# Optimization experiments

Hardware: AMD Instinct MI355X
Metric: run time of the kernel (lower is better)

The kernel has to match this reference:

```python
"""Hybrid bidirectional encoder trunk: DEPTH layers, each with two parallel token mixers
(windowed GQA with sink logits, differential attention) merged by per-channel sigmoid
gates, followed by a gated MLP with a centred depthwise convolution.

Inputs:  x (BATCH, SEQ, D_MODEL) float32 plus per-layer parameters stacked on a leading
         DEPTH axis and one T5 relative-position bias table (N_BUCKETS, HA + HB) shared by
         all layers.
Output:  (BATCH, SEQ, D_MODEL)
"""
import math
import jax, jax.numpy as jnp
from jax import lax
import numpy as np

D_MODEL = 1024
BATCH = 8
SEQ = 2048
DEPTH = 4

HEAD_DIM = 64
HA = 8
KV_A = 2
G_A = HA // KV_A
HB = 4
WA = HA * HEAD_DIM
WB = HB * 2 * HEAD_DIM
WINDOW = 128
BLK = 128
QBLK = 128
N_BUCKETS = 32
MAX_DIST = 128
D_FF = 2816
CONV_WIDTH = 3
EPS = 1e-6
QA_W, KA_W, VA_W = WA, KV_A * HEAD_DIM, KV_A * HEAD_DIM
QB_W, KB_W, VB_W = HB * 2 * HEAD_DIM, HB * 2 * HEAD_DIM, HB * 2 * HEAD_DIM
IN_W = QA_W + KA_W + VA_W + QB_W + KB_W + VB_W


def rms_norm(x, g):
    xf = x.astype(jnp.float32)
    y = xf * lax.rsqrt(jnp.mean(xf * xf, axis=-1, keepdims=True) + EPS)
    return (y * g.astype(jnp.float32)).astype(x.dtype)


def t5_bucket(rel):
    """Bidirectional T5 bucket of relative position rel = key_pos - query_pos (int32)."""
    half = N_BUCKETS // 2
    max_exact = half // 2
    ret = jnp.where(rel > 0, half, 0)
    n = jnp.abs(rel)
    nf = jnp.maximum(n, 1).astype(jnp.float32)
    large = max_exact + (jnp.log(nf / max_exact) / math.log(MAX_DIST / max_exact)
                         * (half - max_exact)).astype(jnp.int32)
    large = jnp.minimum(large, half - 1)
    return ret + jnp.where(n < max_exact, n, large)


def windowed_gqa(q, k, v, sink, bias_tab):
    """q (B,S,HA,hd), k/v (B,S,KV_A,hd), sink (HA,), bias_tab (N_BUCKETS,HA) -> (B,S,WA)."""
    B, S = q.shape[0], q.shape[1]
    nb = S // BLK
    qb = q.reshape(B, nb, BLK, KV_A, G_A, HEAD_DIM)

    def band(t):
        tp = jnp.pad(t, ((0, 0), (BLK, BLK), (0, 0), (0, 0))).reshape(B, nb + 2, BLK, KV_A, HEAD_DIM)
        return jnp.concatenate([tp[:, :-2], tp[:, 1:-1], tp[:, 2:]], axis=2)

    kw, vw = band(k), band(v)
    s = jnp.einsum('bnqkgd,bnskd->bnkgqs', qb, kw).astype(jnp.float32) * (HEAD_DIM ** -0.5)
    rel = jnp.arange(3 * BLK)[None, :] - BLK - jnp.arange(BLK)[:, None]
    kpos = (jnp.arange(nb)[:, None] - 1) * BLK + jnp.arange(3 * BLK)[None, :]
    valid = (jnp.abs(rel) <= WINDOW)[None] & ((kpos >= 0) & (kpos < S))[:, None, :]
    bias = bias_tab[t5_bucket(rel)].astype(jnp.float32).transpose(2, 0, 1)
    s = s + bias.reshape(KV_A, G_A, BLK, 3 * BLK)
    s = jnp.where(valid[None, :, None, None], s, -jnp.inf)
    sink_col = jnp.broadcast_to(sink.astype(jnp.float32).reshape(1, 1, KV_A, G_A, 1, 1),
                                s.shape[:-1] + (1,))
    p = jax.nn.softmax(jnp.concatenate([s, sink_col], axis=-1), axis=-1)[..., :-1]
    o = jnp.einsum('bnkgqs,bnskd->bnqkgd', p.astype(v.dtype), vw)
    return o.reshape(B, S, WA)


def diff_attention(q, k, v, lam, lam_init, subln_g, bias_tab):
    """q/k (B,S,HB,2,hd), v (B,S,HB,2hd), lam scalar, bias_tab (N_BUCKETS,HB) -> (B,S,WB)."""
    B, S = q.shape[0], q.shape[1]
    nb = S // QBLK
    qblocks = q.reshape(B, nb, QBLK, HB, 2, HEAD_DIM).transpose(1, 0, 2, 3, 4, 5)
    kpos = jnp.arange(S)

    def one_block(args):
        qb, i = args
        qpos = i * QBLK + jnp.arange(QBLK)
        bias = bias_tab[t5_bucket(kpos[None, :] - qpos[:, None])].astype(jnp.float32)
        bias = bias.transpose(2, 0, 1)
        s = jnp.einsum('bqhcd,bkhcd->bhcqk', qb, k).astype(jnp.float32) * (HEAD_DIM ** -0.5)
        p = jax.nn.softmax(s + bias[None, :, None], axis=-1)
        a = p[:, :, 0] - lam * p[:, :, 1]
        return jnp.einsum('bhqk,bkhe->bqhe', a.astype(v.dtype), v)

    o = lax.map(one_block, (qblocks, jnp.arange(nb)))
    o = o.transpose(1, 0, 2, 3, 4).reshape(B, S, HB, 2 * HEAD_DIM)
    o = rms_norm(o, subln_g) * (1.0 - lam_init)
    return o.reshape(B, S, WB)


def dwconv_centred(u, w, b):
    """u (B,S,C), w (CONV_WIDTH,C), b (C,): centred depthwise conv over positions."""
    S = u.shape[1]
    pad = CONV_WIDTH // 2
    up = jnp.pad(u, ((0, 0), (pad, pad), (0, 0)))
    out = b
    for j in range(CONV_WIDTH):
        out = out + up[:, j:j + S] * w[j]
    return out


def setup_inputs(seed: int = 0) -> dict:
    key = jax.random.key(seed)
    ks = jax.random.split(key, 24)
    f32 = jnp.float32
    nrm = lambda k, shape, s: jax.random.normal(k, shape, f32) * s
    L, D = DEPTH, D_MODEL
    return {
        "x": nrm(ks[0], (BATCH, SEQ, D), 1.0),
        "ln1_g": 1.0 + nrm(ks[1], (L, D), 0.02),
        "w_in": nrm(ks[2], (L, D, IN_W), D ** -0.5),
        "qn_a": 1.0 + nrm(ks[3], (L, HEAD_DIM), 0.02),
        "kn_a": 1.0 + nrm(ks[4], (L, HEAD_DIM), 0.02),
        "sink": nrm(ks[5], (L, HA), 0.5),
        "qn_b": 1.0 + nrm(ks[6], (L, HEAD_DIM), 0.02),
        "kn_b": 1.0 + nrm(ks[7], (L, HEAD_DIM), 0.02),
        "lam_q1": nrm(ks[8], (L, HEAD_DIM), 0.1),
        "lam_k1": nrm(ks[9], (L, HEAD_DIM), 0.1),
        "lam_q2": nrm(ks[10], (L, HEAD_DIM), 0.1),
        "lam_k2": nrm(ks[11], (L, HEAD_DIM), 0.1),
        "subln_g": 1.0 + nrm(ks[12], (L, 2 * HEAD_DIM), 0.02),
        "rel_bias": nrm(ks[13], (N_BUCKETS, HA + HB), 0.5),
        "w_gate": nrm(ks[14], (L, D, 2 * D), D ** -0.5),
        "b_gate": nrm(ks[15], (L, 2 * D), 0.02),
        "w_a_proj": nrm(ks[16], (L, WA, D), WA ** -0.5),
        "w_b_proj": nrm(ks[17], (L, WB, D), WB ** -0.5),
        "w_o": nrm(ks[18], (L, D, D), D ** -0.5),
        "ln2_g": 1.0 + nrm(ks[19], (L, D), 0.02),
        "w_up": nrm(ks[20], (L, D, 2 * D_FF), D ** -0.5),
        "conv_w": nrm(ks[21], (L, CONV_WIDTH, 2 * D_FF), CONV_WIDTH ** -0.5),
        "conv_b": nrm(ks[22], (L, 2 * D_FF), 0.02),
        "w_down": nrm(ks[23], (L, D_FF, D), D_FF ** -0.5),
    }


def reference(x, ln1_g, w_in, qn_a, kn_a, sink, qn_b, kn_b, lam_q1, lam_k1, lam_q2, lam_k2,
              subln_g, rel_bias, w_gate, b_gate, w_a_proj, w_b_proj, w_o, ln2_g, w_up,
              conv_w, conv_b, w_down):
    B, S, D = x.shape
    bias_a, bias_b = rel_bias[:, :HA], rel_bias[:, HA:]
    cuts = np.cumsum([QA_W, KA_W, VA_W, QB_W, KB_W]).tolist()
    for l in range(DEPTH):
        h = rms_norm(x, ln1_g[l])
        z = h @ w_in[l]
        zqa, zka, zva, zqb, zkb, zvb = jnp.split(z, cuts, axis=-1)
        q_a = rms_norm(zqa.reshape(B, S, HA, HEAD_DIM), qn_a[l])
        k_a = rms_norm(zka.reshape(B, S, KV_A, HEAD_DIM), kn_a[l])
        v_a = zva.reshape(B, S, KV_A, HEAD_DIM)
        o_a = windowed_gqa(q_a, k_a, v_a, sink[l], bias_a)
        q_b = rms_norm(zqb.reshape(B, S, HB, 2, HEAD_DIM), qn_b[l])
        k_b = rms_norm(zkb.reshape(B, S, HB, 2, HEAD_DIM), kn_b[l])
        v_b = zvb.reshape(B, S, HB, 2 * HEAD_DIM)
        lam_init = 0.8 - 0.6 * math.exp(-0.3 * l)
        lam = (jnp.exp(jnp.sum(lam_q1[l].astype(jnp.float32) * lam_k1[l].astype(jnp.float32)))
               - jnp.exp(jnp.sum(lam_q2[l].astype(jnp.float32) * lam_k2[l].astype(jnp.float32)))
               + lam_init)
        o_b = diff_attention(q_b, k_b, v_b, lam, lam_init, subln_g[l], bias_b)
        gates = jax.nn.sigmoid(h @ w_gate[l] + b_gate[l])
        g_a, g_b = gates[..., :D], gates[..., D:]
        mix = g_a * (o_a @ w_a_proj[l]) + g_b * (o_b @ w_b_proj[l])
        x = x + mix @ w_o[l]
        h2 = rms_norm(x, ln2_g[l])
        u = dwconv_centred(h2 @ w_up[l], conv_w[l], conv_b[l])
        val, gate = u[..., :D_FF], u[..., D_FF:]
        x = x + (jax.nn.silu(gate) * val) @ w_down[l]
    return x
```

## Files before the change

### kernel.hip

```cpp
#include <hip/hip_runtime.h>
#include <cstdio>
#include <cstdint>
#include <cmath>
#define MK_EDUP 0

namespace nv {
typedef unsigned short bf16;
constexpr int D = 1024, B = 8, S = 2048, T = B * S, L = 4;
constexpr int HA = 8, KVA = 2, HB = 4, HD = 64;
constexpr int INW = 2304, GW = 2048, ZG = INW + GW;
constexpr int FF = 2816, FF2 = 2 * FF;
constexpr int C_QA = 0, C_KA = 512, C_VA = 640, C_QB = 768, C_KB = 1280, C_VB = 1792, C_G = 2304;
constexpr float EPS = 1e-6f;
constexpr float LOG2E = 1.4426950408889634f;
constexpr float C2 = 0.125f * LOG2E;

__device__ __forceinline__ float bf2f(bf16 v) { return __uint_as_float(((unsigned)v) << 16); }
__device__ __forceinline__ bf16 f2bf(float f) { unsigned u = __float_as_uint(f); return (bf16)((u + 0x7fffu + ((u >> 16) & 1u)) >> 16); }
__device__ __forceinline__ float ldf(const float* p) { return *p; }
__device__ __forceinline__ float ldf(const bf16* p) { return bf2f(*p); }

__device__ __forceinline__ int t5_bucket(int rel) {
    const int n = rel < 0 ? -rel : rel; int v;
    if (n < 8) v = n; else if (n < 12) v = 8; else if (n < 16) v = 9; else if (n < 23) v = 10; else if (n < 32) v = 11;
// ... 548 lines not shown
            kp_[i_] += 64 * ZG; vp_[i_] += 64 * ZG; } } while (0)
#define ATT_SB() __builtin_amdgcn_sched_barrier(0)
    float mhat[2] = {0.f, 0.f}, lsum[2] = {0.f, 0.f};
    f32x4 o[2][NDVB];
#pragma unroll
    for (int qb = 0; qb < 2; ++qb)
#pragma unroll
        for (int d = 0; d < NDVB; ++d) o[qb][d] = (f32x4){0.f, 0.f, 0.f, 0.f};
    const int kfo = (ISB ? map * 8192 : 0) + c16 * 128 + ((g ^ (c16 & 7)) * 16);
    const int vq = (lane & 15) >> 2, vsw = ISB ? (4 * (g & 1) + vq) : (2 * (g & 1) + (vq >> 1));
    const int vfo = VOFF + (4 * g + vq) * VROW + (lane & 3) * 8;
    u32x4 pw[2][2];
    const float cfar_r = ISB ? lut[256 + 128] : 0.f, cfar_l = ISB ? lut[256 - 128] : 0.f;
#define ATT_QK(P, t, so) do { const int kb_ = (t) * 64; float cf_ = 0.f; \
        if (ISB) { if (kb_ - qrow0 - 31 >= 91) cf_ = cfar_r; else if (kb_ + 63 - qrow0 <= -91) cf_ = cfar_l; } \
        const float c0_ = cf_ - mhat[0], c1_ = cf_ - mhat[1]; const f32x4 ci0_ = (f32x4){c0_, c0_, c0_, c0_}, ci1_ = (f32x4){c1_, c1_, c1_, c1_}; \
        ALAS const unsigned char* kp = lds + (so) + kfo; \
        _Pragma("unroll") for (int kb = 0; kb < 4; ++kb) { \
            const bf16x8 k0_ = *(ALAS const bf16x8*)(kp + kb * 2048), k1_ = *(ALAS const bf16x8*)((ALAS const unsigned char*)((unsigned)(size_t)kp ^ 64u) + kb * 2048); \
            P[0][kb] = __builtin_amdgcn_mfma_f32_16x16x32_bf16(k0_, qr[0][0], ci0_, 0, 0, 0); P[1][kb] = __builtin_amdgcn_mfma_f32_16x16x32_bf16(k0_, qr[1][0], ci1_, 0, 0, 0); \
            P[0][kb] = __builtin_amdgcn_mfma_f32_16x16x32_bf16(k1_, qr[0][1], P[0][kb], 0, 0, 0); P[1][kb] = __builtin_amdgcn_mfma_f32_16x16x32_bf16(k1_, qr[1][1], P[1][kb], 0, 0, 0); } } while (0)
#define ATT_DECIDE(P, t, first) do { const int kb_ = (t) * 64; \
        if (!ISB || !((kb_ - qrow0 - 31 >= 91) || (kb_ + 63 - qrow0 <= -91))) { \
            ALAS const float* lp = lut + (kb_ - (qrow0 + c16) + 256 + 4 * g); \
            _Pragma("unroll") for (int qb = 0; qb < 2; ++qb) { float lv_[16]; \
                _Pragma("unroll") for (int kb = 0; kb < 4; ++kb) _Pragma("unroll") for (int r = 0; r < 4; ++r) lv_[4 * kb + r] = lp[16 * kb - 16 * qb + r]; \
                _Pragma("unroll") for (int kb = 0; kb < 4; ++kb) _Pragma("unroll") for (int r = 0; r < 4; ++r) P[qb][kb][r] += lv_[4 * kb + r]; } } \
        float rm0_ = MX3(MX3(P[0][0][0], P[0][0][1], P[0][0][2]), P[0][0][3], P[0][1][0]), rm1_ = MX3(MX3(P[1][0][0], P[1][0][1], P[1][0][2]), P[1][0][3], P[1][1][0]); \
        rm0_ = MX3(MX3(rm0_, P[0][1][1], P[0][1][2]), P[0][1][3], P[0][2][0]); rm1_ = MX3(MX3(rm1_, P[1][1][1], P[1][1][2]), P[1][1][3], P[1][2][0]); \
        rm0_ = MX3(MX3(rm0_, P[0][2][1], P[0][2][2]), P[0][2][3], P[0][3][0]); rm1_ = MX3(MX3(rm1_, P[1][2][1], P[1][2][2]), P[1][2][3], P[1][3][0]); \
        rm0_ = MX3(MX3(rm0_, P[0][3][1], P[0][3][2]), P[0][3][3], rm0_); rm1_ = MX3(MX3(rm1_, P[1][3][1], P[1][3][2]), P[1][3][3], rm1_); \
        if ((first) || __any(__builtin_fmaxf(rm0_, rm1_) > THR)) { \
            const float f0_ = g4_max(rm0_), f1_ = g4_max(rm1_); \
            const float dl0 = (first) ? f0_ : __builtin_fmaxf(f0_, 0.f), dl1 = (first) ? f1_ : __builtin_fmaxf(f1_, 0.f); \
            mhat[0] += dl0; mhat[1] += dl1; \
            _Pragma("unroll") for (int kb = 0; kb < 4; ++kb) { P[0][kb] -= dl0; P[1][kb] -= dl1; } \
            if (!(first)) { const float s0_ = __builtin_amdgcn_exp2f(-dl0), s1_ = __builtin_amdgcn_exp2f(-dl1); lsum[0] *= s0_; lsum[1] *= s1_; \
                _Pragma("unroll") for (int d = 0; d < NDVB; ++d) { o[0][d] *= s0_; o[1][d] *= s1_; } } } } while (0)
#define ATT_FINISH(P) do { \
        _Pragma("unroll") for (int qb = 0; qb < 2; ++qb) { float sa_ = 0.f; \
            _Pragma("unroll") for (int kb = 0; kb < 4; ++kb) _Pragma("unroll") for (int r = 0; r < 4; ++r) { P[qb][kb][r] = __builtin_amdgcn_exp2f(P[qb][kb][r]); sa_ += P[qb][kb][r]; } \
            lsum[qb] += sa_; \
            _Pragma("unroll") for (int s_ = 0; s_ < 2; ++s_) pw[qb][s_] = (u32x4){cvtpk(P[qb][2 * s_][0], P[qb][2 * s_][1]), cvtpk(P[qb][2 * s_][2], P[qb][2 * s_][3]), cvtpk(P[qb][2 * s_ + 1][0], P[qb][2 * s_ + 1][1]), cvtpk(P[qb][2 * s_ + 1][2], P[qb][2 * s_ + 1][3])}; } } while (0)
#define ATT_LDV2(dst, s_, d0_) do { _Pragma("unroll") for (int dd = 0; dd < 2; ++dd) { ALAS const unsigned char* a_ = vp + (s_) * 32 * VROW + ((((d0_) + dd) ^ vsw) * 32); dst[2 * dd] = vtr(a_); dst[2 * dd + 1] = vtr(a_ + 16 * VROW); } } while (0)
#define ATT_PV2(src, s_, d0_) do { __builtin_amdgcn_s_setprio(1); _Pragma("unroll") for (int dd = 0; dd < 2; ++dd) { \
            const bf16x8 vf_ = (bf16x8){src[2 * dd][0], src[2 * dd][1], src[2 * dd][2], src[2 * dd][3], src[2 * dd + 1][0], src[2 * dd + 1][1], src[2 * dd + 1][2], src[2 * dd + 1][3]}; \
            o[0][(d0_) + dd] = __builtin_amdgcn_mfma_f32_16x16x32_bf16(vf_, __builtin_bit_cast(bf16x8, pw[0][s_]), o[0][(d0_) + dd], 0, 0, 0); \
            o[1][(d0_) + dd] = __builtin_amdgcn_mfma_f32_16x16x32_bf16(vf_, __builtin_bit_cast(bf16x8, pw[1][s_]), o[1][(d0_) + dd], 0, 0, 0); } __builtin_amdgcn_s_setprio(0); } while (0)
#define ATT_PV(so) do { ALAS const unsigned char* vp = lds + (so) + vfo; s16x4 va[4], vb[4]; constexpr int NG_ = NDVB / 2; \
        ATT_LDV2(va, 0, 0); ATT_SB(); \
        _Pragma("unroll") for (int k_ = 0; k_ < 2 * NG_; k_ += 2) { \
            ATT_LDV2(vb, (k_ + 1) / NG_, 2 * ((k_ + 1) % NG_)); ATT_SB(); \
            ATT_PV2(va, k_ / NG_, 2 * (k_ % NG_)); ATT_SB(); \
            if (k_ + 2 < 2 * NG_) { ATT_LDV2(va, (k_ + 2) / NG_, 2 * ((k_ + 2) % NG_)); ATT_SB(); } \
            ATT_PV2(vb, (k_ + 1) / NG_, 2 * ((k_ + 1) % NG_)); ATT_SB(); } } while (0)
#define ATT_SLOT(i) (ISB ? (((i) % 3) * BUF) : ((i) * BUF))
#define ATT_STEP(i, PC, PP) do { \
        if (ISB) { asm volatile("s_waitcnt vmcnt(0)" ::: "memory"); __syncthreads(); if ((i) + 1 < nt) ATT_ISSUE(ATT_SLOT((i) + 1)); } \
        ATT_QK(PC, kt0 + (i), ATT_SLOT(i)); ATT_SB(); \
        ATT_FINISH(PP); ATT_SB(); \
        ATT_PV(ATT_SLOT((i) - 1)); ATT_SB(); \
        ATT_DECIDE(PC, kt0 + (i), false); ATT_SB(); } while (0)
    f32x4 pA[2][4], pB[2][4];
    if (ISB) { ATT_ISSUE(0); asm volatile("s_waitcnt vmcnt(0)" ::: "memory"); __syncthreads(); if (nt > 1) ATT_ISSUE(BUF); }
    else {
#pragma unroll 1
        for (int i = 0; i < nt; ++i) ATT_ISSUE(i * BUF);
        asm volatile("s_waitcnt vmcnt(0)" ::: "memory"); __syncthreads();
    }
    ATT_QK(pA, kt0, 0); ATT_SB();
    ATT_DECIDE(pA, kt0, true); ATT_SB();
    int i = 1;
#pragma unroll 1
    for (; i + 1 < nt; i += 2) {
        ATT_STEP(i, pB, pA);
        ATT_STEP(i + 1, pA, pB);
    }
    if (i < nt) {
        ATT_STEP(i, pB, pA);
        ATT_FINISH(pB); ATT_SB(); ATT_PV(ATT_SLOT(nt - 1));
    } else {
        ATT_FINISH(pA); ATT_SB(); ATT_PV(ATT_SLOT(nt - 1));
    }
#undef ATT_ISSUE
#undef ATT_SB
#undef ATT_QK
#undef ATT_DECIDE
#undef ATT_FINISH
#undef ATT_LDV2
#undef ATT_PV2
#undef ATT_PV
#undef ATT_SLOT
#undef ATT_STEP
    float inv[2];
#pragma unroll
    for (int qb = 0; qb < 2; ++qb) { float l_ = g4_sum(lsum[qb]); if (!ISB) l_ += __builtin_amdgcn_exp2f(sink2 - mhat[qb]); inv[qb] = 1.0f / l_; }
    constexpr int DVE = ISB ? 128 : 64, SPITCH = DVE * 2 + 8;
    bf16* obase = odry ? odry + (rowbase + qrow0) * D + (ISB ? (512 + head * 128) : (head * 64)) : zg + (rowbase + qrow0) * ZG + (ISB ? (C_QB + head * 128) : (C_QA + head * 64));
    const size_t opitch = odry ? D : ZG;
    ALAS unsigned char* stg = lds + (ISB ? qsub * 16384 : wid * 4608);
#define ATT_OUT() do { asm volatile("s_waitcnt lgkmcnt(0)" ::: "memory"); \
        constexpr int LPR = DVE / 8, RPI = 64 / LPR; \
        _Pragma("unroll") for (int i_ = 0; i_ < 32 / RPI; ++i_) { const int row_ = i_ * RPI + lane / LPR, ch_ = lane % LPR; \
            const u32x2 a_ = *(ALAS const u32x2*)(stg + row_ * SPITCH + ch_ * 16), b_ = *(ALAS const u32x2*)(stg + row_ * SPITCH + ch_ * 16 + 8); \
            *(u32x4*)(obase + (size_t)row_ * opitch + ch_ * 8) = (u32x4){a_.x, a_.y, b_.x, b_.y}; } } while (0)
    if (ISB) {
        __syncthreads();
        ALAS float* cs = (ALAS float*)lds;
        if (map == 1) {
#pragma unroll
            for (int qb = 0; qb < 2; ++qb) { const float sc = -lam * inv[qb];
#pragma unroll
                for (int d = 0; d < NDVB; ++d)
#pragma unroll
                    for (int r = 0; r < 4; ++r) cs[(qsub * 64 + (qb * NDVB + d) * 4 + r) * 64 + lane] = o[qb][d][r] * sc; } }
        __syncthreads();
        if (map == 0) {
            float rstd[2];
#pragma unroll
            for (int qb = 0; qb < 2; ++qb) { float q = 0.f;
#pragma unroll
                for (int d = 0; d < NDVB; ++d)
#pragma unroll
                    for (int r = 0; r < 4; ++r) { const float v = o[qb][d][r] * inv[qb] + cs[(qsub * 64 + (qb * NDVB + d) * 4 + r) * 64 + lane]; o[qb][d][r] = v; q += v * v; }
                rstd[qb] = rsqrtf(g4_sum(q) * (1.0f / 128.0f) + EPS); }
            asm volatile("s_waitcnt lgkmcnt(0)" ::: "memory");
#pragma unroll
            for (int qb = 0; qb < 2; ++qb)
#pragma unroll
                for (int d = 0; d < NDVB; ++d) { const int dv0 = 16 * d + 4 * g; const f32x4 gv = *(ALAS const f32x4*)(gt + dv0);
                    u32x2 w; w.x = cvtpk(o[qb][d][0] * rstd[qb] * gv[0], o[qb][d][1] * rstd[qb] * gv[1]); w.y = cvtpk(o[qb][d][2] * rstd[qb] * gv[2], o[qb][d][3] * rstd[qb] * gv[3]);
                    *(ALAS u32x2*)(stg + (16 * qb + c16) * SPITCH + dv0 * 2) = w; }
            ATT_OUT();
        }
    } else {
        __syncthreads();
#pragma unroll
        for (int qb = 0; qb < 2; ++qb)
#pragma unroll
            for (int d = 0; d < NDVB; ++d) { const int dv0 = 16 * d + 4 * g;
                u32x2 w; w.x = cvtpk(o[qb][d][0] * inv[qb], o[qb][d][1] * inv[qb]); w.y = cvtpk(o[qb][d][2] * inv[qb], o[qb][d][3] * inv[qb]);
                *(ALAS u32x2*)(stg + (16 * qb + c16) * SPITCH + dv0 * 2) = w; }
        ATT_OUT();
    }
#undef ATT_OUT
    __syncthreads();
}
#undef MX3
}

#ifndef MK_VAR
#define MK_VAR 0
#endif
#define MK_DUP 0
#define MK_DSEL 0
namespace mk {
using namespace nv;
constexpr int NWAVES = 8;
constexpr size_t MiB = 1u << 20;
constexpr size_t WS_CTL = 0, CTL_ZERO_BYTES = 1 * MiB;
constexpr size_t WS_LUT = 512 * 1024;
constexpr size_t WS_SS = 1 * MiB;
constexpr size_t WS_XB = 6 * MiB;
constexpr size_t WS_ZG = 38 * MiB;
constexpr size_t WS_A = 38 * MiB;
constexpr size_t WS_YB = 126 * MiB;
constexpr size_t WS_MIX = 174 * MiB;
constexpr size_t WS_W = 206 * MiB;
constexpr size_t WL_IN = 0, WL_A = (size_t)ZG * D, WL_B = WL_A + (size_t)D * 512, WL_O = WL_B + (size_t)D * 512, WL_UP = WL_O + (size_t)D * D, WL_DN = WL_UP + (size_t)FF2 * D, WL_END = WL_DN + (size_t)D * FF;
constexpr size_t WS_END = 322 * MiB;
static_assert(WS_W + 4 * WL_END * 2 <= WS_END && WS_YB + (size_t)64 * 4 * FF2 * 4 <= WS_MIX && WS_A + (size_t)T * FF * 2 <= WS_YB, "d_ws map");
constexpr int CW_Q = 2048;
constexpr int CW_BAR = 4096;
constexpr int N_PHASES = 1 + 6 * L;
constexpr int RING_OFF = 0, RING_BYTES = 131072, LDSCTL_OFF = RING_BYTES, MISC_OFF = LDSCTL_OFF + 320;
constexpr int LDS_BYTES = 149504;
static_assert(pg8::RTAB_OFF + 8192 <= LDS_BYTES && MISC_OFF + 128 <= pg8::XOFF, "LDS map");

#define GAS __attribute__((address_space(1)))
#define LAS __attribute__((address_space(3)))
typedef unsigned v4u __attribute__((ext_vector_type(4)));
typedef float f32x4 __attribute__((ext_vector_type(4)));
typedef GAS unsigned gu32;
#define RLX_AGENT __ATOMIC_RELAXED, __HIP_MEMORY_SCOPE_AGENT
#define LDS_WAIT() asm volatile("s_waitcnt lgkmcnt(0)" ::: "memory")
#define VM_WAIT() asm volatile("s_waitcnt vmcnt(0)" ::: "memory")
__device__ __forceinline__ unsigned f2bfu(float f) { unsigned u = __builtin_bit_cast(unsigned, f); return (u + 0x7fffu + ((u >> 16) & 1u)) >> 16; }
__device__ __forceinline__ unsigned pk2(float lo, float hi) { return f2bfu(lo) | (f2bfu(hi) << 16); }

#define XB_TMO      128
#define XB_XCNT(j)  (256  + 64 * (j))
#define XB_XSUB(j)  (1280 + 64 * (j))
#define XB_XGEN(j)  (2304 + 64 * (j))
#define XB_TOP      3328
#define XB_TOPGEN   3392
#define XCD_BAR_WORDS 3456
#define XB_SPIN_CAP (1u << 18)

__device__ __forceinline__ unsigned xb_ld(unsigned* p)              { return __hip_atomic_load(p, __ATOMIC_RELAXED, __HIP_MEMORY_SCOPE_AGENT); }
__device__ __forceinline__ unsigned xb_add(unsigned* p, unsigned v) { return __hip_atomic_fetch_add(p, v, __ATOMIC_RELAXED, __HIP_MEMORY_SCOPE_AGENT); }
__device__ __forceinline__ unsigned xb_xcc_id() { return (unsigned)__builtin_amdgcn_s_getreg((3 << 11) | 20) & 0xFu; }
#define XB_SPIN(cond, bar) do { unsigned _sp = 0; while (cond) { __builtin_amdgcn_s_sleep(1); \
    if ((++_sp & 255u) == 0u) { if (xb_ld(&(bar)[XB_TMO])) break; if (_sp > XB_SPIN_CAP) { atomicAdd(&(bar)[XB_TMO], 1u); break; } } } } while (0)

struct XcdBarrier {
    unsigned* bar; unsigned x;
    volatile LAS unsigned* st;
};

__device__ __forceinline__ XcdBarrier xcd_barrier_post(unsigned* bar, volatile LAS unsigned* st) {
    XcdBarrier b; b.bar = bar; b.x = xb_xcc_id(); b.st = st;
    if (threadIdx.x == 0) (void)xb_add(&bar[XB_XCNT(b.x)], 1u);
    return b;
}
__device__ __forceinline__ void xcd_barrier_complete(unsigned* bar, unsigned x, unsigned& nloc, unsigned& nx) {
    const unsigned G = gridDim.x * gridDim.y * gridDim.z;
    unsigned sum, cnt, mine, sp = 0u;
    for (;;) {
        sum = 0u; cnt = 0u; mine = 0u;
#pragma unroll
        for (unsigned j = 0; j < 16; ++j) { const unsigned c = xb_ld(&bar[XB_XCNT(j)]); sum += c; cnt += (c > 0u) ? 1u : 0u; mine = (j == x) ? c : mine; }
        if (sum == G) break;
        __builtin_amdgcn_s_sleep(1);
        if ((++sp & 255u) == 0u) { if (xb_ld(&bar[XB_TMO])) break; if (sp > XB_SPIN_CAP) { atomicAdd(&bar[XB_TMO], 1u); break; } }
    }
    nloc = mine > 0u ? mine : 1u; nx = cnt > 0u ? cnt : 1u;
}

__device__ __forceinline__ void xcd_barrier(const XcdBarrier& b) {
    asm volatile("s_waitcnt vmcnt(0)" ::: "memory");
    __syncthreads();
    if (threadIdx.x == 0) {
        unsigned* bar = b.bar;
        __builtin_amdgcn_s_waitcnt(0);
        unsigned nloc = b.st[0], nx = b.st[1];
        if (nloc == 0u) { xcd_barrier_complete(bar, b.x, nloc, nx); b.st[0] = nloc; b.st[1] = nx; }
        const unsigned old = xb_add(&bar[XB_XSUB(b.x)], 1u);
        const unsigned gen = old / nloc;
        if (old + 1u == (gen + 1u) * nloc) {
            __builtin_amdgcn_fence(__ATOMIC_RELEASE, "agent");
            asm volatile("s_waitcnt vmcnt(0)" ::: "memory");
            const unsigned og = xb_add(&bar[XB_TOP], 1u);
            const unsigned tg = og / nx;
            if (og + 1u == (tg + 1u) * nx) xb_add(&bar[XB_TOPGEN], 1u);
            else XB_SPIN(xb_ld(&bar[XB_TOPGEN]) == tg, bar);
            __builtin_amdgcn_fence(__ATOMIC_ACQUIRE, "agent");
            xb_add(&bar[XB_XGEN(b.x)], 1u);
            asm volatile("s_waitcnt vmcnt(0)" ::: "memory");
        } else {
            XB_SPIN(xb_ld(&bar[XB_XGEN(b.x)]) == gen, bar);
            __builtin_amdgcn_fence(__ATOMIC_ACQUIRE, "agent");
            asm volatile("s_waitcnt vmcnt(0)" ::: "memory");
        }
    }
    __syncthreads();
}


struct Args { const float* in[24]; float* out; unsigned char* ws; int ph_lo, ph_hi, li, pad; };

__device__ __forceinline__ void p0_transpose_item(const float* __restrict__ W, int ldw, int K, int k0, int n0, bf16* __restrict__ WT, int vrow0, const float* __restrict__ gain, LAS float* scr, int lane) {
    f32x4 v[8];
    const float* wp = W + (size_t)(k0 + (lane >> 3)) * ldw + n0 + 4 * (lane & 7);
#pragma unroll
    for (int i = 0; i < 8; ++i) v[i] = __builtin_nontemporal_load((const f32x4*)(wp + (size_t)(8 * i) * ldw));
    if (gain) {
#pragma unroll
        for (int i = 0; i < 8; ++i) v[i] *= gain[k0 + 8 * i + (lane >> 3)];
    }
#pragma unroll
    for (int i = 0; i < 8; ++i) { LAS float* d = scr + (8 * i + (lane >> 3)) * 33 + 4 * (lane & 7); d[0] = v[i].x; d[1] = v[i].y; d[2] = v[i].z; d[3] = v[i].w; }
    LDS_WAIT(); asm volatile("" ::: "memory");
    const int c = lane & 7;
#pragma unroll
    for (int j = 0; j < 4; ++j) { const int n = (lane >> 3) + 8 * j; const LAS float* s = scr + (8 * c) * 33 + n;
        v4u o; o.x = pk2(s[0 * 33], s[1 * 33]); o.y = pk2(s[2 * 33], s[3 * 33]); o.z = pk2(s[4 * 33], s[5 * 33]); o.w = pk2(s[6 * 33], s[7 * 33]);
        *(GAS v4u*)(WT + (size_t)(vrow0 + n) * K + k0 + 8 * c) = o; }
    LDS_WAIT(); asm volatile("" ::: "memory");
}
__device__ __forceinline__ int vrow_in(int c) { const int pn = c >> 8, cr = c & 255, wc = cr >> 6, bj = (cr >> 5) & 1; return pn * 256 + bj * 128 + wc * 32; }
__device__ __forceinline__ int vrow_up(int c) { const int gs = c >= FF ? 1 : 0, cc = c - gs * FF, pn = cc >> 7, wc = (cc >> 5) & 3; return pn * 256 + gs * 128 + wc * 32; }

__device__ __forceinline__ void fill_rtab(LAS unsigned char* lds, const float* __restrict__ ssx) {
    int t = threadIdx.x; asm volatile("" : "+v"(t));
    LAS float* rt = (LAS float*)(lds + pg8::RTAB_OFF); const int row0 = 8 * ((int)blockIdx.x & 7) * 256;
    float v[4];
#pragma unroll
    for (int k = 0; k < 4; ++k) v[k] = ss16(ssx, row0 + t + 512 * k);
#pragma unroll
    for (int k = 0; k < 4; ++k) rt[t + 512 * k] = rsqrtf(v[k] * (1.0f / D) + EPS);
    __syncthreads();
}
__global__ void __launch_bounds__(NWAVES * 64, 2) skel_fwd(Args args) {
    extern __shared__ __attribute__((aligned(16))) unsigned char lds_raw[];
    LAS unsigned char* lds = (LAS unsigned char*)lds_raw;
    volatile LAS unsigned* MISC = (volatile LAS unsigned*)(lds + MISC_OFF);
    const int G = gridDim.x; int vcu; { const int bx = blockIdx.x; vcu = (G % 8 == 0) ? (bx % 8) * (G / 8) + bx / 8 : bx; }
    unsigned char* ws = args.ws;
    gu32* ctl = (gu32*)(ws + WS_CTL);
    float* ss = (float*)(ws + WS_SS); bf16* xb = (bf16*)(ws + WS_XB); bf16* zg = (bf16*)(ws + WS_ZG); bf16* abuf = (bf16*)(ws + WS_A); float* yb = (float*)(ws + WS_YB);
    bf16* mix = (bf16*)(ws + WS_MIX); bf16* wbase = (bf16*)(ws + WS_W); float* xf = args.out;
    float* lutg = (float*)(ws + WS_LUT);
    for (int u = threadIdx.x; u < (LDS_BYTES - LDSCTL_OFF) / 4; u += NWAVES * 64) ((LAS unsigned*)(lds + LDSCTL_OFF))[u] = 0u;
    __syncthreads();
    XcdBarrier bar = xcd_barrier_post((unsigned*)(ctl + CW_BAR) + args.li * XCD_BAR_WORDS, MISC + 8);

#pragma unroll 1
    for (int ph = args.ph_lo; ph < args.ph_hi; ++ph) {
        const int l = ph > 0 ? (ph - 1) / 6 : 0, p = ph > 0 ? (ph - 1) % 6 + 1 : 0;
        bf16* wl = wbase + (size_t)l * WL_END;
        float* ss1 = ss + (size_t)((2 * l) & 3) * T * 16; float* ss2 = ss + (size_t)((2 * l + 1) & 3) * T * 16; float* ss3 = (l + 1 < L) ? ss + (size_t)((2 * l + 2) & 3) * T * 16 : nullptr;
#ifndef MK_ONLY
#define MK_ONLY 0x7f
#endif
        const int dupp = ((args.pad >> 8) & 0xff) - 1;
#pragma unroll 1
        for (int rep = (p == dupp) ? 0 : 1; rep < 2; ++rep) {
        if (p == 0 && (MK_ONLY & 1)) {
            int tid0 = threadIdx.x; asm volatile("" : "+v"(tid0));
            const int lane0 = tid0 & 63, wave = __builtin_amdgcn_readfirstlane(tid0 >> 6);
            LAS float* scr = (LAS float*)(lds + RING_OFF + wave * 16384);
            const int gw = vcu * NWAVES + wave, NGW = G * NWAVES;
            constexpr int I_IN = (D / 64) * (INW / 32), I_G = (D / 64) * (GW / 32), I_A = (512 / 64) * (D / 32), I_O = (D / 64) * (D / 32), I_UP = (D / 64) * (FF2 / 32), I_DN = (FF / 64) * (D / 32);
            constexpr int I_LAYER = I_IN + I_G + 2 * I_A + I_O + I_UP + I_DN;
            for (int i = gw * 64 + lane0; i < 12 * att::LUT_STRIDE; i += NGW * 64) { const int hh = i / att::LUT_STRIDE, j = i - hh * att::LUT_STRIDE, rel = j - 256, ar = rel < 0 ? -rel : rel;
                float v = 0.f; if (j <= 512) v = (hh < 8 && ar > 128) ? att::NEG : args.in[13][t5_bucket(rel) * 12 + hh] * LOG2E;
                lutg[i] = v; }
            for (int m = gw; m < T; m += 2 * NGW) {
                const int m2 = m + NGW;
                const GAS f32x4* xr = (const GAS f32x4*)(args.in[0] + (size_t)m * D) + lane0; const GAS f32x4* xr2 = (const GAS f32x4*)(args.in[0] + (size_t)m2 * D) + lane0;
                GAS unsigned long long* o8 = (GAS unsigned long long*)(xb + (size_t)m * D) + lane0; GAS unsigned long long* o82 = (GAS unsigned long long*)(xb + (size_t)m2 * D) + lane0;
                f32x4 va[4], vb[4];
#pragma unroll
                for (int j = 0; j < 4; ++j) { va[j] = xr[64 * j]; vb[j] = xr2[64 * j]; }
                float s = 0.f, s2 = 0.f;
#pragma unroll
                for (int j = 0; j < 4; ++j) { const f32x4 v = va[j], w = vb[j]; s += (v.x * v.x + v.y * v.y) + (v.z * v.z + v.w * v.w); s2 += (w.x * w.x + w.y * w.y) + (w.z * w.z + w.w * w.w);
                    o8[64 * j] = (unsigned long long)pk2(v.x, v.y) | ((unsigned long long)pk2(v.z, v.w) << 32); o82[64 * j] = (unsigned long long)pk2(w.x, w.y) | ((unsigned long long)pk2(w.z, w.w) << 32); }
                s = wave_sum(s); s2 = wave_sum(s2);
                ss16_store(ss, m, s, lane0); ss16_store(ss, m2, s2, lane0);
            }
        } else if (p == 1 && (MK_ONLY & 2)) {
            pg8::SchedStd S; S.init(xb, D, wl + WL_IN, D, T, ZG - 256, G, (int)blockIdx.x);
            S.fix = (rep == 0 && MK_VAR == 8) ? 1 : 0;
            fill_rtab(lds, ss1);
            pg8::EpiIn E{zg, ss1, args.in[3] + l * 64, args.in[4] + l * 64, args.in[6] + l * 64, args.in[7] + l * 64, args.in[15] + l * GW, (args.pad >> 25) & 1};
            pg8::gemm_phase<pg8::EpiIn, pg8::SchedStd, true, true>(lds + RING_OFF, D, D, S, E);
        } else if (p == 2 && (MK_ONLY & 4)) {
            int lop = l; asm volatile("" : "+s"(lop));
            const float lam_init = 0.8f - 0.6f * __expf(-0.3f * (float)lop);
            int ln = threadIdx.x; asm volatile("" : "+v"(ln)); ln &= 63;
            const float d1 = wave_sum(args.in[8][l * 64 + ln] * args.in[9][l * 64 + ln]), d2 = wave_sum(args.in[10][l * 64 + ln] * args.in[11][l * 64 + ln]);
            const float lam = __expf(d1) - __expf(d2) + lam_init;
            if ((vcu & 3) == 0 && rep == 1) {
                pg8::SchedStd S1; S1.init(xb, D, wl + WL_IN, D, T, ZG, G, (int)blockIdx.x); S1.one = 1; S1.opm = 8 * (vcu >> 5) + ((vcu & 31) >> 2); S1.opn = 16;
                fill_rtab(lds, ss1);
                pg8::EpiIn E1{zg, ss1, args.in[3] + l * 64, args.in[4] + l * 64, args.in[6] + l * 64, args.in[7] + l * 64, args.in[15] + l * GW, 0};
                pg8::gemm_phase<pg8::EpiIn, pg8::SchedStd, true, true>(lds + RING_OFF, D, D, S1, E1);
            }
            att::attn_tables(lds, lutg, args.in[12] + l * 128, 1.0f - lam_init);
            const int dsel = args.pad >> 16;
            if (rep == 1 || dsel != 2)
            for (int ui = vcu; ui < 512; ui += G) { const int bh = ui >> 4, qb = ui & 15; if (rep == 0 && MK_VAR == 7 && (vcu & 1)) {} else if (rep == 0) att::attn_unit<true, (MK_VAR == 7 ? 0 : MK_VAR)>(lds, zg, lutg, bh >> 2, bh & 3, qb * 128, nullptr, lam, 1.0f - lam_init, args.in[12] + l * 128, mix);
                else att::attn_unit<true, 0>(lds, zg, lutg, bh >> 2, bh & 3, qb * 128, nullptr, lam, 1.0f - lam_init, args.in[12] + l * 128, nullptr); }
            if (rep == 1 || dsel != 1) {
                unsigned* qctr = (unsigned*)(ctl + CW_Q + 64 * (2 * l + rep));
                for (;;) {
                    if (threadIdx.x == 0) MISC[4] = __hip_atomic_fetch_add(qctr, 1u, __ATOMIC_RELAXED, __HIP_MEMORY_SCOPE_AGENT);
                    __syncthreads();
                    const int ui = (int)MISC[4];
                    __syncthreads();
                    if (ui >= 512) break;
                    const int bk = ui >> 5, qb = ui & 31; att::attn_unit<false>(lds, zg, lutg, bk >> 1, bk & 1, qb * 64, args.in[5] + l * HA, 0.f, 0.f, nullptr, rep == 0 ? mix : nullptr);
                }
            }
        } else if (p == 3 && (MK_ONLY & 8)) {
            pg8::SchedMix S; S.b.init(zg + C_QA, ZG, wl + WL_A, 512, T, D, G, (int)blockIdx.x); S.A1 = (const char*)(zg + C_QB); S.Bt1 = (const char*)(wl + WL_B);
            pg8::EpiMix E{zg, mix};
            pg8::gemm_phase<pg8::EpiMix, pg8::SchedMix, true, true>(lds + RING_OFF, 512, ZG, S, E);
        } else if (p == 4 && (MK_ONLY & 16)) {
            pg8::SchedStd S; S.init(mix, D, wl + WL_O, D, T, D, G, (int)blockIdx.x);
            pg8::EpiRes E{l == 0 ? args.in[0] : xf, xf, xb, ss2};
            pg8::gemm_phase<pg8::EpiRes, pg8::SchedStd, true, true>(lds + RING_OFF, D, D, S, E);
        } else if (p == 5 && (MK_ONLY & 32)) {
            pg8::SchedStd S; S.init(xb, D, wl + WL_UP, D, T, FF2, G, (int)blockIdx.x);
            fill_rtab(lds, ss2);
            pg8::EpiUp E{abuf, ss2, args.in[21] + (size_t)l * 3 * FF2, args.in[22] + (size_t)l * FF2, yb, (args.pad >> 24) & 1};
            pg8::gemm_phase<pg8::EpiUp, pg8::SchedStd, true, true>(lds + RING_OFF, D, D, S, E);
        } else if (MK_ONLY & 64) {
            pg8::SchedDown S; S.b.init(abuf, FF, wl + WL_DN, FF, T, D, G, (int)blockIdx.x); S.yb = (args.pad & 1) ? nullptr : yb; S.cw = args.in[21] + (size_t)l * 3 * FF2; S.cb = args.in[22] + (size_t)l * FF2; S.a = abuf;
            pg8::EpiRes E{xf, xf, ss3 ? xb : nullptr, ss3};
            pg8::gemm_phase<pg8::EpiRes, pg8::SchedDown, true, true>(lds + RING_OFF, FF, FF, S, E);
        }
        {
            int ph2 = ph; asm volatile("" : "+s"(ph2));
            const int l2 = ph2 > 0 ? (ph2 - 1) / 6 : 0, p2 = ph2 > 0 ? (ph2 - 1) % 6 + 1 : 0;
            const int G2 = gridDim.x, bx2 = blockIdx.x;
            int cl = -1, cw0 = 0, cnw = 1;
            if (p2 == 0) { cl = 0; cw0 = ((G2 % 8 == 0) ? (bx2 % 8) * (G2 / 8) + bx2 / 8 : bx2) * NWAVES; cnw = G2 * NWAVES; }
            else if (p2 == 5 && l2 + 1 < L && G2 == 256 && bx2 >= 128) { cl = l2 + 1; cw0 = (bx2 - 128) * NWAVES; cnw = 128 * NWAVES; }
            if (cl >= 0) {
                bf16* wbase2 = (bf16*)(args.ws + WS_W);
                int tid0 = threadIdx.x; asm volatile("" : "+v"(tid0));
                const int lane0 = tid0 & 63, wave = __builtin_amdgcn_readfirstlane(tid0 >> 6);
                LAS float* scr = (LAS float*)(lds + RING_OFF + wave * 16384);
                constexpr int I_IN = (D / 64) * (INW / 32), I_G = (D / 64) * (GW / 32), I_A = (512 / 64) * (D / 32), I_O = (D / 64) * (D / 32), I_UP = (D / 64) * (FF2 / 32), I_DN = (FF / 64) * (D / 32);
                constexpr int I_LAYER = I_IN + I_G + 2 * I_A + I_O + I_UP + I_DN;
                const int ll = cl; bf16* w = wbase2 + (size_t)ll * WL_END;
#pragma unroll 1
                for (int it = cw0 + wave; it < I_LAYER; it += cnw) {
                    int r = it;
                    if (r < I_IN) { const int nb = r % (INW / 32), kb = r / (INW / 32); p0_transpose_item(args.in[2] + (size_t)ll * D * INW, INW, D, 64 * kb, 32 * nb, w + WL_IN, vrow_in(32 * nb), args.in[1] + ll * D, scr, lane0); continue; } r -= I_IN;
                    if (r < I_G) { const int nb = r % (GW / 32), kb = r / (GW / 32); p0_transpose_item(args.in[14] + (size_t)ll * D * GW, GW, D, 64 * kb, 32 * nb, w + WL_IN, vrow_in(INW + 32 * nb), args.in[1] + ll * D, scr, lane0); continue; } r -= I_G;
                    if (r < I_A) { const int nb = r % (D / 32), kb = r / (D / 32); p0_transpose_item(args.in[16] + (size_t)ll * 512 * D, D, 512, 64 * kb, 32 * nb, w + WL_A, 32 * nb, nullptr, scr, lane0); continue; } r -= I_A;
                    if (r < I_A) { const int nb = r % (D / 32), kb = r / (D / 32); p0_transpose_item(args.in[17] + (size_t)ll * 512 * D, D, 512, 64 * kb, 32 * nb, w + WL_B, 32 * nb, nullptr, scr, lane0); continue; } r -= I_A;
                    if (r < I_O) { const int nb = r % (D / 32), kb = r / (D / 32); p0_transpose_item(args.in[18] + (size_t)ll * D * D, D, D, 64 * kb, 32 * nb, w + WL_O, 32 * nb, nullptr, scr, lane0); continue; } r -= I_O;
                    if (r < I_UP) { const int nb = r % (FF2 / 32), kb = r / (FF2 / 32); p0_transpose_item(args.in[20] + (size_t)ll * D * FF2, FF2, D, 64 * kb, 32 * nb, w + WL_UP, vrow_up(32 * nb), args.in[19] + ll * D, scr, lane0); continue; } r -= I_UP;
                    { const int nb = r % (D / 32), kb = r / (D / 32); p0_transpose_item(args.in[23] + (size_t)ll * FF * D, D, FF, 64 * kb, 32 * nb, w + WL_DN, 32 * nb, nullptr, scr, lane0); }
                }
            }
        }
        }
        if (ph + 1 < args.ph_hi) xcd_barrier(bar);
    }
}
}

extern "C" void kernel_launch(void* const* d_in, const int* in_sizes, int n_in, void* d_out, int out_size, void* d_ws, size_t ws_size, hipStream_t stream) {
    using namespace nv;
    static int grid = 0;
    if (grid == 0) {
        if (n_in != 24 || in_sizes[0] != T * D || out_size != T * D || ws_size < mk::WS_END) { fprintf(stderr, "kernel_launch: built for 24 inputs, x/out of %d floats, >= %zu bytes of workspace; got n_in %d, out %d, ws %zu; nothing launched\n", T * D, (size_t)mk::WS_END, n_in, out_size, ws_size); grid = -1; return; }
        int dev = 0, cus = 0, per_cu = 0;
        if (hipGetDevice(&dev) != hipSuccess || hipDeviceGetAttribute(&cus, hipDeviceAttributeMultiprocessorCount, dev) != hipSuccess) { fprintf(stderr, "kernel_launch: device query failed; nothing launched\n"); grid = -1; return; }
        if (hipFuncSetAttribute((const void*)mk::skel_fwd, hipFuncAttributeMaxDynamicSharedMemorySize, mk::LDS_BYTES) != hipSuccess) { fprintf(stderr, "kernel_launch: hipFuncSetAttribute failed (needs %d bytes of dynamic LDS)\n", mk::LDS_BYTES); grid = -1; return; }
        if (hipOccupancyMaxActiveBlocksPerMultiprocessor(&per_cu, (const void*)mk::skel_fwd, mk::NWAVES * 64, mk::LDS_BYTES) != hipSuccess || per_cu < 1) fprintf(stderr, "kernel_launch: note: occupancy query reports %d workgroups per CU\n", per_cu);
        (void)hipGetLastError();
        grid = cus;
        if (grid != 256) fprintf(stderr, "kernel_launch: the unit schedules are built for 256 CUs; this device reports %d\n", cus);
    }
    if (grid < 0) return;
    if (hipMemsetAsync((unsigned char*)d_ws + mk::WS_CTL, 0, mk::CTL_ZERO_BYTES, stream) != hipSuccess) { fprintf(stderr, "kernel_launch: memset of the control words failed; nothing launched\n"); return; }
    mk::Args a{};
    for (int i = 0; i < 24; ++i) a.in[i] = (const float*)d_in[i];
    a.out = (float*)d_out; a.ws = (unsigned char*)d_ws; a.ph_lo = 0; a.ph_hi = mk::N_PHASES; a.li = 0;
    a.pad = (MK_DUP << 8) | (MK_DSEL << 16);
    hipLaunchKernelGGL(mk::skel_fwd, dim3(grid), dim3(mk::NWAVES * 64), mk::LDS_BYTES, stream, a);
}
```

Measured before the change: 2.968 ms.

## Remap work by XCD and use XCD-local barriers between selected phases

```diff
diff --git a/kernel.hip b/kernel.hip
--- a/kernel.hip
+++ b/kernel.hip
@@ -724,8 +724,9 @@
 #ifndef MK_VAR
 #define MK_VAR 0
 #endif
-#define MK_DUP 0
+#define MK_DUP 1
 #define MK_DSEL 0
+#define MK_XSW 0
 namespace mk {
 using namespace nv;
 constexpr int NWAVES = 8;
@@ -743,7 +744,7 @@
 constexpr size_t WS_END = 322 * MiB;
 static_assert(WS_W + 4 * WL_END * 2 <= WS_END && WS_YB + (size_t)64 * 4 * FF2 * 4 <= WS_MIX && WS_A + (size_t)T * FF * 2 <= WS_YB, "d_ws map");
 constexpr int CW_Q = 2048;
-constexpr int CW_BAR = 4096;
+constexpr int CW_BAR = 8192;
 constexpr int N_PHASES = 1 + 6 * L;
 constexpr int RING_OFF = 0, RING_BYTES = 131072, LDSCTL_OFF = RING_BYTES, MISC_OFF = LDSCTL_OFF + 320;
 constexpr int LDS_BYTES = 149504;
@@ -766,7 +767,9 @@
 #define XB_XGEN(j)  (2304 + 64 * (j))
 #define XB_TOP      3328
 #define XB_TOPGEN   3392
-#define XCD_BAR_WORDS 3456
+#define XB_LSUB(j)  (3456 + 64 * (j))
+#define XB_LGEN(j)  (4480 + 64 * (j))
+#define XCD_BAR_WORDS 5504
 #define XB_SPIN_CAP (1u << 18)
 
 __device__ __forceinline__ unsigned xb_ld(unsigned* p)              { return __hip_atomic_load(p, __ATOMIC_RELAXED, __HIP_MEMORY_SCOPE_AGENT); }
@@ -782,21 +785,22 @@
 
 __device__ __forceinline__ XcdBarrier xcd_barrier_post(unsigned* bar, volatile LAS unsigned* st) {
     XcdBarrier b; b.bar = bar; b.x = xb_xcc_id(); b.st = st;
-    if (threadIdx.x == 0) (void)xb_add(&bar[XB_XCNT(b.x)], 1u);
+    if (threadIdx.x == 0) { st[2] = b.x; st[3] = xb_add(&bar[XB_XCNT(b.x)], 1u); }
     return b;
 }
-__device__ __forceinline__ void xcd_barrier_complete(unsigned* bar, unsigned x, unsigned& nloc, unsigned& nx) {
+__device__ __forceinline__ void xcd_barrier_complete(unsigned* bar, unsigned x, unsigned& nloc, unsigned& nx, unsigned& even) {
     const unsigned G = gridDim.x * gridDim.y * gridDim.z;
-    unsigned sum, cnt, mine, sp = 0u;
+    unsigned sum, cnt, mine, odd, sp = 0u;
     for (;;) {
-        sum = 0u; cnt = 0u; mine = 0u;
-#pragma unroll
-        for (unsigned j = 0; j < 16; ++j) { const unsigned c = xb_ld(&bar[XB_XCNT(j)]); sum += c; cnt += (c > 0u) ? 1u : 0u; mine = (j == x) ? c : mine; }
+        sum = 0u; cnt = 0u; mine = 0u; odd = 0u;
+#pragma unroll
+        for (unsigned j = 0; j < 16; ++j) { const unsigned c = xb_ld(&bar[XB_XCNT(j)]); sum += c; cnt += (c > 0u) ? 1u : 0u; mine = (j == x) ? c : mine; odd += (c != 0u && c != 32u) ? 1u : 0u; }
         if (sum == G) break;
         __builtin_amdgcn_s_sleep(1);
         if ((++sp & 255u) == 0u) { if (xb_ld(&bar[XB_TMO])) break; if (sp > XB_SPIN_CAP) { atomicAdd(&bar[XB_TMO], 1u); break; } }
     }
     nloc = mine > 0u ? mine : 1u; nx = cnt > 0u ? cnt : 1u;
+    even = (sum == G && G == 256u && cnt == 8u && odd == 0u) ? 1u : 0u;
 }
 
 __device__ __forceinline__ void xcd_barrier(const XcdBarrier& b) {
@@ -806,7 +810,7 @@
         unsigned* bar = b.bar;
         __builtin_amdgcn_s_waitcnt(0);
         unsigned nloc = b.st[0], nx = b.st[1];
-        if (nloc == 0u) { xcd_barrier_complete(bar, b.x, nloc, nx); b.st[0] = nloc; b.st[1] = nx; }
+        if (nloc == 0u) { unsigned even; xcd_barrier_complete(bar, b.x, nloc, nx, even); b.st[0] = nloc; b.st[1] = nx; b.st[4] = even; }
         const unsigned old = xb_add(&bar[XB_XSUB(b.x)], 1u);
         const unsigned gen = old / nloc;
         if (old + 1u == (gen + 1u) * nloc) {
@@ -828,6 +832,22 @@
     __syncthreads();
 }
 
+__device__ __forceinline__ void xcd_local_barrier(const XcdBarrier& b) {
+    asm volatile("s_waitcnt vmcnt(0)" ::: "memory");
+    __syncthreads();
+    if (threadIdx.x == 0) {
+        unsigned* bar = b.bar;
+        __builtin_amdgcn_s_waitcnt(0);
+        const unsigned nloc = b.st[0];
+        const unsigned old = xb_add(&bar[XB_LSUB(b.x)], 1u);
+        const unsigned gen = old / nloc;
+        if (old + 1u == (gen + 1u) * nloc) xb_add(&bar[XB_LGEN(b.x)], 1u);
+        else XB_SPIN(xb_ld(&bar[XB_LGEN(b.x)]) == gen, bar);
+        __builtin_amdgcn_fence(__ATOMIC_ACQUIRE, "agent");
+        asm volatile("s_waitcnt vmcnt(0)" ::: "memory");
+    }
+    __syncthreads();
+}
 
 struct Args { const float* in[24]; float* out; unsigned char* ws; int ph_lo, ph_hi, li, pad; };
 
@@ -853,9 +873,9 @@
 __device__ __forceinline__ int vrow_in(int c) { const int pn = c >> 8, cr = c & 255, wc = cr >> 6, bj = (cr >> 5) & 1; return pn * 256 + bj * 128 + wc * 32; }
 __device__ __forceinline__ int vrow_up(int c) { const int gs = c >= FF ? 1 : 0, cc = c - gs * FF, pn = cc >> 7, wc = (cc >> 5) & 3; return pn * 256 + gs * 128 + wc * 32; }
 
-__device__ __forceinline__ void fill_rtab(LAS unsigned char* lds, const float* __restrict__ ssx) {
+__device__ __forceinline__ void fill_rtab(LAS unsigned char* lds, const float* __restrict__ ssx, int bxv) {
     int t = threadIdx.x; asm volatile("" : "+v"(t));
-    LAS float* rt = (LAS float*)(lds + pg8::RTAB_OFF); const int row0 = 8 * ((int)blockIdx.x & 7) * 256;
+    LAS float* rt = (LAS float*)(lds + pg8::RTAB_OFF); const int row0 = 8 * (bxv & 7) * 256;
     float v[4];
 #pragma unroll
     for (int k = 0; k < 4; ++k) v[k] = ss16(ssx, row0 + t + 512 * k);
@@ -863,11 +883,13 @@
     for (int k = 0; k < 4; ++k) rt[t + 512 * k] = rsqrtf(v[k] * (1.0f / D) + EPS);
     __syncthreads();
 }
+__device__ __forceinline__ int cur_bxv(volatile LAS unsigned* MISC, int pad = 0) { int b = blockIdx.x; const unsigned ev = MISC[12]; if (ev && !(pad & (1 << 27))) b = (int)(MISC[11] * 8u + MISC[10]); return __builtin_amdgcn_readfirstlane(b); }
+__device__ __forceinline__ int cur_vcu(volatile LAS unsigned* MISC, int pad = 0) { const int b = cur_bxv(MISC, pad), G = gridDim.x; return (G % 8 == 0) ? (b % 8) * (G / 8) + b / 8 : b; }
 __global__ void __launch_bounds__(NWAVES * 64, 2) skel_fwd(Args args) {
     extern __shared__ __attribute__((aligned(16))) unsigned char lds_raw[];
     LAS unsigned char* lds = (LAS unsigned char*)lds_raw;
     volatile LAS unsigned* MISC = (volatile LAS unsigned*)(lds + MISC_OFF);
-    const int G = gridDim.x; int vcu; { const int bx = blockIdx.x; vcu = (G % 8 == 0) ? (bx % 8) * (G / 8) + bx / 8 : bx; }
+    const int G = gridDim.x;
     unsigned char* ws = args.ws;
     gu32* ctl = (gu32*)(ws + WS_CTL);
     float* ss = (float*)(ws + WS_SS); bf16* xb = (bf16*)(ws + WS_XB); bf16* zg = (bf16*)(ws + WS_ZG); bf16* abuf = (bf16*)(ws + WS_A); float* yb = (float*)(ws + WS_YB);
@@ -880,6 +902,8 @@
 #pragma unroll 1
     for (int ph = args.ph_lo; ph < args.ph_hi; ++ph) {
         const int l = ph > 0 ? (ph - 1) / 6 : 0, p = ph > 0 ? (ph - 1) % 6 + 1 : 0;
+#define BXV() cur_bxv(MISC, args.pad)
+#define VCU() cur_vcu(MISC, args.pad)
         bf16* wl = wbase + (size_t)l * WL_END;
         float* ss1 = ss + (size_t)((2 * l) & 3) * T * 16; float* ss2 = ss + (size_t)((2 * l + 1) & 3) * T * 16; float* ss3 = (l + 1 < L) ? ss + (size_t)((2 * l + 2) & 3) * T * 16 : nullptr;
 #ifndef MK_ONLY
@@ -892,7 +916,7 @@
             int tid0 = threadIdx.x; asm volatile("" : "+v"(tid0));
             const int lane0 = tid0 & 63, wave = __builtin_amdgcn_readfirstlane(tid0 >> 6);
             LAS float* scr = (LAS float*)(lds + RING_OFF + wave * 16384);
-            const int gw = vcu * NWAVES + wave, NGW = G * NWAVES;
+            const int gw = VCU() * NWAVES + wave, NGW = G * NWAVES;
             constexpr int I_IN = (D / 64) * (INW / 32), I_G = (D / 64) * (GW / 32), I_A = (512 / 64) * (D / 32), I_O = (D / 64) * (D / 32), I_UP = (D / 64) * (FF2 / 32), I_DN = (FF / 64) * (D / 32);
             constexpr int I_LAYER = I_IN + I_G + 2 * I_A + I_O + I_UP + I_DN;
             for (int i = gw * 64 + lane0; i < 12 * att::LUT_STRIDE; i += NGW * 64) { const int hh = i / att::LUT_STRIDE, j = i - hh * att::LUT_STRIDE, rel = j - 256, ar = rel < 0 ? -rel : rel;
@@ -913,9 +937,9 @@
                 ss16_store(ss, m, s, lane0); ss16_store(ss, m2, s2, lane0);
             }
         } else if (p == 1 && (MK_ONLY & 2)) {
-            pg8::SchedStd S; S.init(xb, D, wl + WL_IN, D, T, ZG - 256, G, (int)blockIdx.x);
+            pg8::SchedStd S; S.init(xb, D, wl + WL_IN, D, T, ZG - 256, G, BXV());
             S.fix = (rep == 0 && MK_VAR == 8) ? 1 : 0;
-            fill_rtab(lds, ss1);
+            fill_rtab(lds, ss1, BXV());
             pg8::EpiIn E{zg, ss1, args.in[3] + l * 64, args.in[4] + l * 64, args.in[6] + l * 64, args.in[7] + l * 64, args.in[15] + l * GW, (args.pad >> 25) & 1};
             pg8::gemm_phase<pg8::EpiIn, pg8::SchedStd, true, true>(lds + RING_OFF, D, D, S, E);
         } else if (p == 2 && (MK_ONLY & 4)) {
@@ -924,50 +948,52 @@
             int ln = threadIdx.x; asm volatile("" : "+v"(ln)); ln &= 63;
             const float d1 = wave_sum(args.in[8][l * 64 + ln] * args.in[9][l * 64 + ln]), d2 = wave_sum(args.in[10][l * 64 + ln] * args.in[11][l * 64 + ln]);
             const float lam = __expf(d1) - __expf(d2) + lam_init;
-            if ((vcu & 3) == 0 && rep == 1) {
-                pg8::SchedStd S1; S1.init(xb, D, wl + WL_IN, D, T, ZG, G, (int)blockIdx.x); S1.one = 1; S1.opm = 8 * (vcu >> 5) + ((vcu & 31) >> 2); S1.opn = 16;
-                fill_rtab(lds, ss1);
+            if ((VCU() & 3) == 0 && rep == 1) {
+                pg8::SchedStd S1; S1.init(xb, D, wl + WL_IN, D, T, ZG, G, BXV()); S1.one = 1; { const int vc = VCU(); S1.opm = 8 * (vc >> 5) + ((vc & 31) >> 2); } S1.opn = 16;
+                fill_rtab(lds, ss1, BXV());
                 pg8::EpiIn E1{zg, ss1, args.in[3] + l * 64, args.in[4] + l * 64, args.in[6] + l * 64, args.in[7] + l * 64, args.in[15] + l * GW, 0};
                 pg8::gemm_phase<pg8::EpiIn, pg8::SchedStd, true, true>(lds + RING_OFF, D, D, S1, E1);
             }
             att::attn_tables(lds, lutg, args.in[12] + l * 128, 1.0f - lam_init);
             const int dsel = args.pad >> 16;
             if (rep == 1 || dsel != 2)
-            for (int ui = vcu; ui < 512; ui += G) { const int bh = ui >> 4, qb = ui & 15; if (rep == 0 && MK_VAR == 7 && (vcu & 1)) {} else if (rep == 0) att::attn_unit<true, (MK_VAR == 7 ? 0 : MK_VAR)>(lds, zg, lutg, bh >> 2, bh & 3, qb * 128, nullptr, lam, 1.0f - lam_init, args.in[12] + l * 128, mix);
+            for (int k_ = 0; k_ < 2; ++k_) { const int vcu = VCU(); const int ui = vcu + k_ * G; if (ui >= 512) break; const int bh = ui >> 4, qb = ui & 15; if (rep == 0 && MK_VAR == 7 && (vcu & 1)) {} else if (rep == 0) att::attn_unit<true, (MK_VAR == 7 ? 0 : MK_VAR)>(lds, zg, lutg, bh >> 2, bh & 3, qb * 128, nullptr, lam, 1.0f - lam_init, args.in[12] + l * 128, mix);
                 else att::attn_unit<true, 0>(lds, zg, lutg, bh >> 2, bh & 3, qb * 128, nullptr, lam, 1.0f - lam_init, args.in[12] + l * 128, nullptr); }
             if (rep == 1 || dsel != 1) {
-                unsigned* qctr = (unsigned*)(ctl + CW_Q + 64 * (2 * l + rep));
                 for (;;) {
+                    const int team = 0, per = 512;
+                    unsigned* qctr = (unsigned*)(ctl + CW_Q + 64 * ((2 * l + rep) * 8 + team));
                     if (threadIdx.x == 0) MISC[4] = __hip_atomic_fetch_add(qctr, 1u, __ATOMIC_RELAXED, __HIP_MEMORY_SCOPE_AGENT);
                     __syncthreads();
-                    const int ui = (int)MISC[4];
+                    const int uq = (int)MISC[4];
                     __syncthreads();
-                    if (ui >= 512) break;
+                    if (uq >= per) break;
+                    const int ui = team * per + uq;
                     const int bk = ui >> 5, qb = ui & 31; att::attn_unit<false>(lds, zg, lutg, bk >> 1, bk & 1, qb * 64, args.in[5] + l * HA, 0.f, 0.f, nullptr, rep == 0 ? mix : nullptr);
                 }
             }
         } else if (p == 3 && (MK_ONLY & 8)) {
-            pg8::SchedMix S; S.b.init(zg + C_QA, ZG, wl + WL_A, 512, T, D, G, (int)blockIdx.x); S.A1 = (const char*)(zg + C_QB); S.Bt1 = (const char*)(wl + WL_B);
+            pg8::SchedMix S; S.b.init(zg + C_QA, ZG, wl + WL_A, 512, T, D, G, BXV()); S.A1 = (const char*)(zg + C_QB); S.Bt1 = (const char*)(wl + WL_B);
             pg8::EpiMix E{zg, mix};
             pg8::gemm_phase<pg8::EpiMix, pg8::SchedMix, true, true>(lds + RING_OFF, 512, ZG, S, E);
         } else if (p == 4 && (MK_ONLY & 16)) {
-            pg8::SchedStd S; S.init(mix, D, wl + WL_O, D, T, D, G, (int)blockIdx.x);
+            pg8::SchedStd S; S.init(mix, D, wl + WL_O, D, T, D, G, BXV());
             pg8::EpiRes E{l == 0 ? args.in[0] : xf, xf, xb, ss2};
             pg8::gemm_phase<pg8::EpiRes, pg8::SchedStd, true, true>(lds + RING_OFF, D, D, S, E);
         } else if (p == 5 && (MK_ONLY & 32)) {
-            pg8::SchedStd S; S.init(xb, D, wl + WL_UP, D, T, FF2, G, (int)blockIdx.x);
-            fill_rtab(lds, ss2);
+            pg8::SchedStd S; S.init(xb, D, wl + WL_UP, D, T, FF2, G, BXV());
+            fill_rtab(lds, ss2, BXV());
             pg8::EpiUp E{abuf, ss2, args.in[21] + (size_t)l * 3 * FF2, args.in[22] + (size_t)l * FF2, yb, (args.pad >> 24) & 1};
             pg8::gemm_phase<pg8::EpiUp, pg8::SchedStd, true, true>(lds + RING_OFF, D, D, S, E);
         } else if (MK_ONLY & 64) {
-            pg8::SchedDown S; S.b.init(abuf, FF, wl + WL_DN, FF, T, D, G, (int)blockIdx.x); S.yb = (args.pad & 1) ? nullptr : yb; S.cw = args.in[21] + (size_t)l * 3 * FF2; S.cb = args.in[22] + (size_t)l * FF2; S.a = abuf;
+            pg8::SchedDown S; S.b.init(abuf, FF, wl + WL_DN, FF, T, D, G, BXV()); S.yb = (args.pad & 1) ? nullptr : yb; S.cw = args.in[21] + (size_t)l * 3 * FF2; S.cb = args.in[22] + (size_t)l * FF2; S.a = abuf;
             pg8::EpiRes E{xf, xf, ss3 ? xb : nullptr, ss3};
             pg8::gemm_phase<pg8::EpiRes, pg8::SchedDown, true, true>(lds + RING_OFF, FF, FF, S, E);
         }
         {
             int ph2 = ph; asm volatile("" : "+s"(ph2));
             const int l2 = ph2 > 0 ? (ph2 - 1) / 6 : 0, p2 = ph2 > 0 ? (ph2 - 1) % 6 + 1 : 0;
-            const int G2 = gridDim.x, bx2 = blockIdx.x;
+            const int G2 = gridDim.x; int bx2 = blockIdx.x; { const unsigned ev2 = MISC[12]; if (ev2 && !(args.pad & (1 << 27))) bx2 = (int)(MISC[11] * 8u + MISC[10]); } bx2 = __builtin_amdgcn_readfirstlane(bx2);
             int cl = -1, cw0 = 0, cnw = 1;
             if (p2 == 0) { cl = 0; cw0 = ((G2 % 8 == 0) ? (bx2 % 8) * (G2 / 8) + bx2 / 8 : bx2) * NWAVES; cnw = G2 * NWAVES; }
             else if (p2 == 5 && l2 + 1 < L && G2 == 256 && bx2 >= 128) { cl = l2 + 1; cw0 = (bx2 - 128) * NWAVES; cnw = 128 * NWAVES; }
@@ -993,7 +1019,7 @@
             }
         }
         }
-        if (ph + 1 < args.ph_hi) xcd_barrier(bar);
+        if (ph + 1 < args.ph_hi) { int pq = ph; asm volatile("" : "+s"(pq)); const unsigned ev3 = MISC[12]; const bool loc = ev3 != 0u && !(args.pad & (1 << 26)) && pq > 0 && (pq - 1) % 6 >= 2 && (pq - 1) % 6 != 5; if (__builtin_amdgcn_readfirstlane((int)loc)) xcd_local_barrier(bar); else xcd_barrier(bar); }
     }
 }
 }
@@ -1016,6 +1042,6 @@
     mk::Args a{};
     for (int i = 0; i < 24; ++i) a.in[i] = (const float*)d_in[i];
     a.out = (float*)d_out; a.ws = (unsigned char*)d_ws; a.ph_lo = 0; a.ph_hi = mk::N_PHASES; a.li = 0;
-    a.pad = (MK_DUP << 8) | (MK_DSEL << 16);
+    a.pad = (MK_DUP << 8) | (MK_DSEL << 16) | (MK_XSW << 26);
     hipLaunchKernelGGL(mk::skel_fwd, dim3(grid), dim3(mk::NWAVES * 64), mk::LDS_BYTES, stream, a);
 }
```

Result: no change. 2.967 ms (-0.0%).
